# Kernel tuning notes

Measured on AMD Instinct MI355X. Metric: run time of the kernel, lower is better.

The kernel has to match this reference:

```python
"""Hybrid autoregressive decoder trunk: DEPTH layers of
  x = x + 1/2 * SwiGLU_1(RMSNorm(x))                         (macaron half-step before mixing)
  u = RMSNorm(x); z = u @ W_in   (columns partitioned among pooling, GLA, SSM and the 3 branch gates)
  y_pool = causal multi-scale pooling mixer (4 channel groups, trailing windows 2/4/8/16)
  y_gla  = chunked gated linear attention (4 heads, low-rank forget gate, output gate)
  y_ssm  = S5-style complex-diagonal SSM (groups of 16 channels, 64 complex states each) + GLU
  x = x + (sum_b sigmoid(gate_b(u)) * (y_b @ W_br[b])) @ W_out
  x = x + 1/2 * SwiGLU_2(RMSNorm(x))                         (macaron half-step after mixing)
followed by one final RMSNorm.
Input x: (BATCH, SEQ, D_MODEL) float32; output: (BATCH, SEQ, D_MODEL).
"""
import jax
import jax.numpy as jnp
from jax import lax
import numpy as np

D_MODEL = 2048
BATCH = 4
SEQ = 4096
DEPTH = 2

D_FF = ((8 * D_MODEL // 3 + 255) // 256) * 256
EPS = 1e-6
POOL_WIDTH = D_MODEL // 4
POOL_WINDOWS = (2, 4, 8, 16)
POOL_GROUP = POOL_WIDTH // len(POOL_WINDOWS)
GLA_HEADS = 4
GLA_WIDTH = D_MODEL // 2
GLA_DK = GLA_WIDTH // 2 // GLA_HEADS
GLA_DV = GLA_WIDTH // GLA_HEADS
GLA_GATE_RANK = 16
GLA_TAU = 16.0
GLA_CHUNK = 64
SSM_WIDTH = D_MODEL // 4
SSM_GROUP = 16
SSM_GROUPS = SSM_WIDTH // SSM_GROUP
SSM_STATE = 64
DT_MIN = 1e-3
DT_MAX = 1e-1
N_BRANCH = 3
MIX_WIDTH = POOL_WIDTH + GLA_WIDTH + SSM_WIDTH
IN_SIZES = (POOL_WIDTH, GLA_HEADS * GLA_DK, GLA_HEADS * GLA_DK, GLA_WIDTH, GLA_WIDTH,
            GLA_GATE_RANK, SSM_WIDTH, N_BRANCH * D_MODEL)
IN_WIDTH = sum(IN_SIZES)


def rms_norm(x, g):
    xf = x.astype(jnp.float32)
    y = xf * lax.rsqrt(jnp.mean(xf * xf, axis=-1, keepdims=True) + EPS)
    return (y * g.astype(jnp.float32)).astype(x.dtype)


def swiglu(x, w_gate, w_up, w_down):
    return (jax.nn.silu(x @ w_gate) * (x @ w_up)) @ w_down


def split_columns(z):
    idx = np.cumsum(IN_SIZES)[:-1].tolist()
    return jnp.split(z, idx, axis=-1)


def pool_mixer(x, w_group, scale):
    """x: (B,S,POOL_WIDTH). Per group: trailing mean over window w (cumulative-sum form,
    count excludes positions before the sequence start) minus the token, then a per-group
    linear map and a per-channel scale."""
    B, S, _ = x.shape
    xf = x.astype(jnp.float32).reshape(B, S, len(POOL_WINDOWS), POOL_GROUP)
    csum = jnp.cumsum(xf, axis=1)
    pos = jnp.arange(1, S + 1, dtype=jnp.float32)
    means = []
    for i, w in enumerate(POOL_WINDOWS):
        c = csum[:, :, i]
        lagged = jnp.pad(c, ((0, 0), (w, 0), (0, 0)))[:, :S]
        means.append((c - lagged) / jnp.minimum(pos, float(w))[:, None])
    mean = jnp.stack(means, axis=2)
    mixed = jnp.einsum('bsgc,gcd->bsgd', mean - xf, w_group.astype(jnp.float32))
    return (mixed.reshape(B, S, POOL_WIDTH) * scale.astype(jnp.float32)).astype(x.dtype)


def gla_mixer(q, k, v, r, gate_lr, w_gate2, gate_bias, norm_gain):
    """Chunked gated linear attention. q,k: (B,S,H*dk); v,r: (B,S,H*dv); gate_lr: (B,S,rank).
    S_t = diag(alpha_t) S_{t-1} + k_t^T v_t, o_t = q_t S_t, alpha_t = sigmoid(.)^(1/tau)."""
    B, S, _ = q.shape
    H, C = GLA_HEADS, GLA_CHUNK
    N = S // C
    f32 = jnp.float32
    log_a = jax.nn.log_sigmoid((gate_lr @ w_gate2 + gate_bias).astype(f32)) / GLA_TAU

    def chunks(t, d):
        return t.reshape(B, N, C, H, d).transpose(0, 3, 1, 2, 4)

    qc = chunks(q.astype(f32), GLA_DK) * (GLA_DK ** -0.5)
    kc = chunks(k.astype(f32), GLA_DK)
    vc = chunks(v.astype(f32), GLA_DV)
    bc = jnp.cumsum(chunks(log_a, GLA_DK), axis=3)
    b_last = bc[:, :, :, C - 1:C, :]
    b_mid = bc[:, :, :, C // 2 - 1:C // 2, :]
    causal = jnp.tril(jnp.ones((C, C), dtype=bool))
    scores = jnp.einsum('bhnid,bhnjd->bhnij', qc * jnp.exp(bc - b_mid), kc * jnp.exp(b_mid - bc))
    scores = jnp.where(causal, scores, 0.0)
    o_intra = jnp.einsum('bhnij,bhnjv->bhniv', scores, vc)
    q_dec = qc * jnp.exp(bc)
    kv = jnp.einsum('bhncd,bhncv->nbhdv', kc * jnp.exp(b_last - bc), vc)
    chunk_decay = jnp.exp(b_last[:, :, :, 0, :]).transpose(2, 0, 1, 3)

    def step(state, inp):
        dec, kv_n = inp
        return dec[..., None] * state + kv_n, state

    _, states = lax.scan(step, jnp.zeros((B, H, GLA_DK, GLA_DV), f32), (chunk_decay, kv))
    o_inter = jnp.einsum('bhncd,nbhdv->bhncv', q_dec, states)
    o = (o_intra + o_inter).transpose(0, 2, 3, 1, 4).reshape(B, S, H, GLA_DV)
    o = o * lax.rsqrt(jnp.mean(o * o, axis=-1, keepdims=True) + EPS)
    o = o.reshape(B, S, GLA_WIDTH) * norm_gain.astype(f32)
    return (o * jax.nn.silu(r.astype(f32))).astype(q.dtype)


def s5_mixer(x, a_re, a_im, log_dt, b_re, b_im, c_re, c_im, d, w_glu):
    """x: (B,S,SSM_WIDTH). Each group of 16 channels drives one 64-dim complex-diagonal state
    (MIMO). ZOH: A_bar = exp(dt*A), B_bar = (A_bar - 1)/A * B. y = Re(C h) + D x, then GLU."""
    B, S, _ = x.shape
    f32 = jnp.float32
    a_re, a_im = a_re.astype(f32), a_im.astype(f32)
    b_re, b_im = b_re.astype(f32), b_im.astype(f32)
    xf = x.astype(f32)
    xg = xf.reshape(B, S, SSM_GROUPS, SSM_GROUP)
    dt = jnp.exp(log_dt.astype(f32))[:, None]
    mag = jnp.exp(dt * a_re)
    ab_re = mag * jnp.cos(dt * a_im)
    ab_im = mag * jnp.sin(dt * a_im)
    den = a_re * a_re + a_im * a_im
    f_re = ((ab_re - 1.0) * a_re + ab_im * a_im) / den
    f_im = (ab_im * a_re - (ab_re - 1.0) * a_im) / den
    bb_re = f_re[..., None] * b_re - f_im[..., None] * b_im
    bb_im = f_re[..., None] * b_im + f_im[..., None] * b_re
    u_re = jnp.einsum('bsgh,gph->bsgp', xg, bb_re)
    u_im = jnp.einsum('bsgh,gph->bsgp', xg, bb_im)

    def combine(e1, e2):
        a1r, a1i, h1r, h1i = e1
        a2r, a2i, h2r, h2i = e2
        return (a2r * a1r - a2i * a1i, a2r * a1i + a2i * a1r,
                a2r * h1r - a2i * h1i + h2r, a2r * h1i + a2i * h1r + h2i)

    def scan_one(ur, ui):
        ar = jnp.broadcast_to(ab_re, ur.shape)
        ai = jnp.broadcast_to(ab_im, ur.shape)
        _, _, hr, hi = lax.associative_scan(combine, (ar, ai, ur, ui), axis=0)
        return hr, hi

    h_re, h_im = jax.vmap(scan_one)(u_re, u_im)
    y = (jnp.einsum('bsgp,ghp->bsgh', h_re, c_re.astype(f32))
         - jnp.einsum('bsgp,ghp->bsgh', h_im, c_im.astype(f32)))
    y = y.reshape(B, S, SSM_WIDTH) + d.astype(f32) * xf
    y = jax.nn.gelu(y)
    y = y * jax.nn.sigmoid(y @ w_glu.astype(f32))
    return y.astype(x.dtype)


def _normal(key, shape, std):
    return jax.random.normal(key, shape, jnp.float32) * std


def setup_inputs(seed: int = 0) -> dict:
    key = jax.random.key(seed)
    k = jax.random.split(key, 32)
    L, D, F = DEPTH, D_MODEL, D_FF
    G, P, HG = SSM_GROUPS, SSM_STATE, SSM_GROUP
    nq = len(POOL_WINDOWS)
    a_im = jnp.pi * jnp.arange(P, dtype=jnp.float32)
    return {
        'x': _normal(k[0], (BATCH, SEQ, D), 1.0),
        'ffn1_norm': 1.0 + _normal(k[1], (L, D), 0.02),
        'ffn1_w_gate': _normal(k[2], (L, D, F), D ** -0.5),
        'ffn1_w_up': _normal(k[3], (L, D, F), D ** -0.5),
        'ffn1_w_down': _normal(k[4], (L, F, D), F ** -0.5),
        'mix_norm': 1.0 + _normal(k[5], (L, D), 0.02),
        'w_in': _normal(k[6], (L, D, IN_WIDTH), D ** -0.5),
        'pool_w': _normal(k[7], (L, nq, POOL_GROUP, POOL_GROUP), POOL_GROUP ** -0.5),
        'pool_scale': 1.0 + _normal(k[8], (L, POOL_WIDTH), 0.1),
        'gla_w_gate2': _normal(k[9], (L, GLA_GATE_RANK, GLA_HEADS * GLA_DK), GLA_GATE_RANK ** -0.5),
        'gla_gate_bias': _normal(k[10], (L, GLA_HEADS * GLA_DK), 0.01),
        'gla_norm': 1.0 + _normal(k[11], (L, GLA_WIDTH), 0.02),
        'ssm_a_re': -0.5 + _normal(k[12], (L, G, P), 0.01),
        'ssm_a_im': a_im + _normal(k[13], (L, G, P), 0.01),
        'ssm_log_dt': jax.random.uniform(k[14], (L, G), jnp.float32,
                                         float(np.log(DT_MIN)), float(np.log(DT_MAX))),
        'ssm_b_re': _normal(k[15], (L, G, P, HG), (2 * HG) ** -0.5),
        'ssm_b_im': _normal(k[16], (L, G, P, HG), (2 * HG) ** -0.5),
        'ssm_c_re': _normal(k[17], (L, G, HG, P), (2 * P) ** -0.5),
        'ssm_c_im': _normal(k[18], (L, G, HG, P), (2 * P) ** -0.5),
        'ssm_d': _normal(k[19], (L, SSM_WIDTH), 1.0),
        'ssm_w_glu': _normal(k[20], (L, SSM_WIDTH, SSM_WIDTH), SSM_WIDTH ** -0.5),
        'w_branch': _normal(k[21], (L, MIX_WIDTH, D), (MIX_WIDTH // 2) ** -0.5),
        'w_out': _normal(k[22], (L, D, D), D ** -0.5),
        'ffn2_norm': 1.0 + _normal(k[23], (L, D), 0.02),
        'ffn2_w_gate': _normal(k[24], (L, D, F), D ** -0.5),
        'ffn2_w_up': _normal(k[25], (L, D, F), D ** -0.5),
        'ffn2_w_down': _normal(k[26], (L, F, D), F ** -0.5),
        'final_norm': 1.0 + _normal(k[27], (D,), 0.02),
    }


def reference(x, ffn1_norm, ffn1_w_gate, ffn1_w_up, ffn1_w_down, mix_norm, w_in,
              pool_w, pool_scale, gla_w_gate2, gla_gate_bias, gla_norm,
              ssm_a_re, ssm_a_im, ssm_log_dt, ssm_b_re, ssm_b_im, ssm_c_re, ssm_c_im,
              ssm_d, ssm_w_glu, w_branch, w_out,
              ffn2_norm, ffn2_w_gate, ffn2_w_up, ffn2_w_down, final_norm):
    B, S, D = x.shape
    p0, p1 = POOL_WIDTH, POOL_WIDTH + GLA_WIDTH
    for l in range(DEPTH):
        x = x + 0.5 * swiglu(rms_norm(x, ffn1_norm[l]), ffn1_w_gate[l], ffn1_w_up[l], ffn1_w_down[l])
        u = rms_norm(x, mix_norm[l])
        z = u @ w_in[l]
        p_in, q, k, v, r, g_lr, s_in, gate_logits = split_columns(z)
        y_pool = pool_mixer(p_in, pool_w[l], pool_scale[l])
        y_gla = gla_mixer(q, k, v, r, g_lr, gla_w_gate2[l], gla_gate_bias[l], gla_norm[l])
        y_ssm = s5_mixer(s_in, ssm_a_re[l], ssm_a_im[l], ssm_log_dt[l], ssm_b_re[l], ssm_b_im[l],
                         ssm_c_re[l], ssm_c_im[l], ssm_d[l], ssm_w_glu[l])
        gates = jax.nn.sigmoid(gate_logits.astype(jnp.float32)).astype(x.dtype).reshape(B, S, N_BRANCH, D)
        wb = w_branch[l]
        merged = (gates[:, :, 0] * (y_pool @ wb[:p0])
                  + gates[:, :, 1] * (y_gla @ wb[p0:p1])
                  + gates[:, :, 2] * (y_ssm @ wb[p1:]))
        x = x + merged @ w_out[l]
        x = x + 0.5 * swiglu(rms_norm(x, ffn2_norm[l]), ffn2_w_gate[l], ffn2_w_up[l], ffn2_w_down[l])
    return rms_norm(x, final_norm)
```

## Files before the change

### kernel.hip

```cpp
#include <hip/hip_runtime.h>
#include <hip/hip_cooperative_groups.h>
#include <cstdio>
#include <cstdint>
namespace cg = cooperative_groups;

#ifndef MK_MULTI_LAUNCH
#define MK_MULTI_LAUNCH 0
#endif

#define LAS __attribute__((address_space(3)))
typedef unsigned short bf16_t;
typedef short bf16x8 __attribute__((ext_vector_type(8)));
typedef float f32x4 __attribute__((ext_vector_type(4)));
typedef unsigned u32x4 __attribute__((ext_vector_type(4)));
typedef unsigned u32x2 __attribute__((ext_vector_type(2)));

constexpr int T = 16384, DM = 2048, FF = 5632, SEQ = 4096;
constexpr int ZW = 10240;
constexpr int ZC_POOL = 0, ZC_Q = 512, ZC_K = 1024, ZC_V = 1536, ZC_R = 2560, ZC_S = 3584, ZC_G = 4096;
constexpr int YC_GLA = 512, YC_SSM = 1536;
constexpr int INW = 10256;
constexpr float EPS = 1e-6f;

constexpr size_t MiB = 1u << 20;
// ... 48 lines not shown
#else
#define ST_OUT(p, v) (*(p) = (v))
#endif
#ifdef NT_OUT2
#define ST_OUT2(p, v) __builtin_nontemporal_store((v), (p))
#else
#define ST_OUT2(p, v) (*(p) = (v))
#endif
namespace pg8 {
constexpr int BM = 256, BK = 64, HALF = 128, HTB = HALF * BK * 2, STAGE_BYTES = 8 * HTB, NXCD = 8, WGM = PG8_WGM;
__host__ __device__ __forceinline__ int lds_byte(int r, int c) { const int st = (r >> 4) * 2 + (c >> 5), rr = r & 15, cc = c & 31, ob = rr * 64 + cc * 2; return st * 1024 + (ob ^ (((ob >> 9) & 1) << 5)); }
__host__ __device__ __forceinline__ void stage_rc(int b, int& R, int& C) { const int st = b / 1024, sb = b % 1024, swz = sb ^ (((sb >> 9) & 1) << 5); R = (st >> 1) * 16 + swz / 64; C = (st & 1) * 32 + (swz % 64) / 2; }
__host__ __device__ __forceinline__ int perm32(int rho) { const int n = rho >> 4, i = rho & 15; return 8 * (i >> 2) + 4 * n + (i & 3); }

struct Unit { int pm, pn, seg; };
struct Gemm { const bf16_t* A; const bf16_t* Bt; int M, N, K, lda, ldb; };

struct StaticOrder {
    static constexpr bool SEGMENTED = false;
    int nM, nN, nwg, G, c;
    __device__ __forceinline__ int koff(const Unit&) const { return 0; }
    __device__ __forceinline__ int nt(const Unit&) const { return 0; }
    __device__ void init(int M, int N, int G_, int c_) { nM = M / BM; nN = N / BM; nwg = nM * nN; G = G_; c = c_; }
    __device__ bool next(int i, Unit& u) const {
        const long L = (long)i * G + c; if (L >= nwg) return false;
        int wgid = (int)L; { const int q = nwg / NXCD, r = nwg % NXCD, xcd = wgid % NXCD, off = wgid / NXCD; wgid = (xcd < r ? xcd * (q + 1) : r * (q + 1) + (xcd - r) * q) + off; }
        const int nig = WGM * nN, gid = wgid / nig, fm = gid * WGM, gsz = (nM - fm) < WGM ? (nM - fm) : WGM;
        u.pm = fm + ((wgid % nig) % gsz); u.pn = (wgid % nig) / gsz; u.seg = 0; return true;
    }
};
struct BranchOrder : StaticOrder {
// ... 28 lines not shown
#define PG8_BAR __builtin_amdgcn_s_barrier()
#define PG8_SCHED __builtin_amdgcn_sched_barrier(0)
    Unit cur, nxt; int ui = 0;
    if (!S.next(0, cur)) return;
    f32x4 acc[2][2][4][2];
#pragma unroll
    for (int a = 0; a < 2; ++a)
#pragma unroll
        for (int b = 0; b < 2; ++b)
#pragma unroll
            for (int m = 0; m < 4; ++m)
#pragma unroll
                for (int n = 0; n < 2; ++n) acc[a][b][m][n] = (f32x4){0.f, 0.f, 0.f, 0.f};
    bf16x8 At[4][2], B0[2][2], B1[2][2];
    int nt = Sched::SEGMENTED ? S.nt(cur) : g.K / BK;
    const char* cA = (const char*)g.A + (size_t)cur.pm * tstepA + (size_t)S.koff(cur) * 2; const char* cB = (const char*)g.Bt + (size_t)cur.pn * tstepB + (size_t)S.koff(cur) * 2;
    PG8_STAGE(PG8_SB(0, 0), cB, voffB); PG8_STAGE(PG8_SB(0, 1), cB + hstepB, voffB); PG8_STAGE(PG8_SA(0, 0), cA, voffA); PG8_STAGE(PG8_SA(0, 1), cA + hstepA, voffA);
    if (wr == 1) PG8_BAR;
    PG8_WAIT_V(2); PG8_BAR;
    PG8_STAGE(PG8_SB(1, 0), cB + kstep, voffB); PG8_STAGE(PG8_SA(1, 0), cA + kstep, voffA); PG8_STAGE(PG8_SB(1, 1), cB + hstepB + kstep, voffB);
    PG8_WAIT_V(6); PG8_BAR;
    for (;;) {
        const bool has_next = S.next(ui + 1, nxt);
        const char* nA = has_next ? (const char*)g.A + (size_t)nxt.pm * tstepA + (size_t)S.koff(nxt) * 2 : cA; const char* nB = has_next ? (const char*)g.Bt + (size_t)nxt.pn * tstepB + (size_t)S.koff(nxt) * 2 : cB;
        for (int t = 0; t < nt; t += 2) {
            const bool last = (t == nt - 2);
            const char* a1 = cA + (size_t)(t + 1) * kstep;
            const char* a2 = last ? nA : cA + (size_t)(t + 2) * kstep; const char* b2 = last ? nB : cB + (size_t)(t + 2) * kstep;
            const char* a3 = a2 + kstep; const char* b3 = b2 + kstep;
            PG8_LDB(B0, 0, 0); PG8_LDB(B1, 0, 1); PG8_SCHED; PG8_LDA(At, 0, 0); PG8_STAGE(PG8_SA(1, 1), a1 + hstepA, voffA);
            PG8_WAIT_V(8); PG8_WAIT_L(0); PG8_BAR; PG8_MMA(0, 0, At, B0); PG8_MMA(0, 1, At, B1); PG8_BAR; PG8_SCHED;
            PG8_LDA(At, 0, 1); PG8_STAGE(PG8_SB(0, 0), b2, voffB); PG8_STAGE(PG8_SB(0, 1), b2 + hstepB, voffB); PG8_STAGE(PG8_SA(0, 0), a2, voffA);
            PG8_WAIT_V(8); PG8_WAIT_L(0); PG8_BAR; PG8_MMA(1, 0, At, B0); PG8_MMA(1, 1, At, B1); PG8_BAR; PG8_SCHED;
            PG8_LDB(B0, 1, 0); PG8_LDB(B1, 1, 1); PG8_SCHED; PG8_LDA(At, 1, 0); PG8_STAGE(PG8_SA(0, 1), a2 + hstepA, voffA);
            PG8_WAIT_V(8); PG8_WAIT_L(0); PG8_BAR; PG8_MMA(0, 0, At, B0); PG8_MMA(0, 1, At, B1); PG8_BAR; PG8_SCHED;
            PG8_LDA(At, 1, 1); PG8_STAGE(PG8_SB(1, 0), b3, voffB); PG8_STAGE(PG8_SB(1, 1), b3 + hstepB, voffB); PG8_STAGE(PG8_SA(1, 0), a3, voffA);
            PG8_WAIT_V(8); PG8_WAIT_L(0); PG8_BAR; PG8_MMA(1, 0, At, B0); PG8_MMA(1, 1, At, B1); PG8_BAR; PG8_SCHED;
        }
#ifndef NO_ALIGN
// ... 70 lines not shown
                const float rinv = rsqrtf((float)rss[row] * (1.f / (16777216.f * DM)) + EPS);
#pragma unroll
                for (int bj = 0; bj < 2; ++bj) {
                    float h[8];
#pragma unroll
                    for (int n = 0; n < 2; ++n)
#pragma unroll
                        for (int j = 0; j < 4; ++j) { const float v = acc[ai][bj][m][n][j] * rinv; h[n * 4 + j] = sg ? sigmoid_f(v) : v; }
                    u32x4 o; o.x = pk2(h[0], h[1]); o.y = pk2(h[2], h[3]); o.z = pk2(h[4], h[5]); o.w = pk2(h[6], h[7]);
                    ST_OUT((u32x4*)(dst + (size_t)row * pitch + bj * bjstep), o);
                }
            }
    }
};
struct EpiResid {
    const float* xin; float* xout; bf16_t* XB; unsigned long long* rssn; float scale;
    __device__ __forceinline__ void operator()(AccRef acc, const Unit& u, int wr, int wc, int fr, int fq) const {
        const int row0 = u.pm * BM + wr * 64 + fr, col0 = u.pn * BM + wc * 32 + 8 * fq;
#pragma unroll
        for (int ai = 0; ai < 2; ++ai)
#pragma unroll
            for (int m = 0; m < 4; ++m) {
                const int row = row0 + ai * HALF + m * 16;
                float ss = 0.f;
#pragma unroll
                for (int bj = 0; bj < 2; ++bj) {
                    const size_t off = (size_t)row * DM + col0 + bj * HALF;
                    f32x4 x0 = *(const f32x4*)(xin + off), x1 = *(const f32x4*)(xin + off + 4);
                    x0 = x0 + acc[ai][bj][m][0] * scale; x1 = x1 + acc[ai][bj][m][1] * scale;
                    ST_OUT2((f32x4*)(xout + off), x0); ST_OUT2((f32x4*)(xout + off + 4), x1);
                    u32x4 o; o.x = pk2(x0[0], x0[1]); o.y = pk2(x0[2], x0[3]); o.z = pk2(x1[0], x1[1]); o.w = pk2(x1[2], x1[3]);
                    ST_OUT2((u32x4*)(XB + off), o);
                    ss += x0[0] * x0[0] + x0[1] * x0[1] + x0[2] * x0[2] + x0[3] * x0[3] + x1[0] * x1[0] + x1[1] * x1[1] + x1[2] * x1[2] + x1[3] * x1[3];
                }
                ss += __shfl_xor(ss, 16); ss += __shfl_xor(ss, 32);
                if (fq == 0) atomicAdd(rssn + row, (unsigned long long)(ss * 16777216.f));
            }
    }
};
struct EpiBranch {
    const bf16_t* G0; bf16_t* MB;
    __device__ __forceinline__ void operator()(AccRef acc, const Unit& u, int wr, int wc, int fr, int fq) const {
        const int row0 = u.pm * BM + wr * 64 + fr, col0 = u.pn * BM + wc * 32 + 8 * fq;
        const bf16_t* G = G0 + u.seg * 2048; const bool accum = u.seg > 0;
#pragma unroll
        for (int ai = 0; ai < 2; ++ai)
#pragma unroll
// ... 251 lines not shown
            sum[4] += m * bflo(v[j].z); sum[5] += m * bfhi(v[j].z); sum[6] += m * bflo(v[j].w); sum[7] += m * bfhi(v[j].w); }
        const float inv = 1.f / (float)cnt;
        u32x4 o; o.x = pk2(sum[0] * inv - bflo(v[0].x), sum[1] * inv - bfhi(v[0].x)); o.y = pk2(sum[2] * inv - bflo(v[0].y), sum[3] * inv - bfhi(v[0].y));
        o.z = pk2(sum[4] * inv - bflo(v[0].z), sum[5] * inv - bfhi(v[0].z)); o.w = pk2(sum[6] * inv - bflo(v[0].w), sum[7] * inv - bfhi(v[0].w));
        *(u32x4*)(Y + (size_t)t * DM + c0) = o;
    }
}
__device__ __forceinline__ void phase_pool(const Args& a, int G) {
    const bf16_t* Z = (const bf16_t*)(a.ws + WS_Z); bf16_t* Y = (bf16_t*)(a.ws + WS_Y);
    pool_group<2>(Z, Y, 0, G); pool_group<4>(Z, Y, 128, G); pool_group<8>(Z, Y, 256, G); pool_group<16>(Z, Y, 384, G);
}

constexpr int OFF_BC = 0, OFF_QP = 32768, OFF_KP = 50176, OFF_OB = 0, OFF_QD = 67584, OFF_VT = 84992, OFF_PB = 121856, OFF_GL = 131072, OFF_TOT = 135168;
constexpr int PQ = 136, PV = 72, POB = 260;

__device__ __forceinline__ void gla_bc(const Args& a, int l, unsigned char* lds, int t0, int h) {
    const int tid = otid(), d = tid & 127, jq = tid >> 7;
    float* BC = (float*)(lds + OFF_BC); float* GL = (float*)(lds + OFF_GL); float* TOT = (float*)(lds + OFF_TOT);
    const float* GLR = (const float*)(a.ws + WS_GLR);
    const float* w2 = a.in[I_GW2] + (size_t)l * 16 * 512; const float* gb = a.in[I_GB] + (size_t)l * 512;
    for (int i = tid; i < 1024; i += 512) GL[i] = GLR[(size_t)t0 * 16 + i];
    float w[16];
#pragma unroll
    for (int r = 0; r < 16; ++r) w[r] = w2[r * 512 + h * 128 + d];
    const float bias = gb[h * 128 + d];
    __syncthreads();
    float run = 0.f;
#pragma unroll 4
    for (int jj = 0; jj < 16; ++jj) {
        const int j = jq * 16 + jj;
        float z = bias;
#pragma unroll
        for (int r = 0; r < 16; ++r) z += GL[j * 16 + r] * w[r];
        const float la = (fminf(z, 0.f) - __logf(1.f + __expf(-fabsf(z)))) * (1.f / 16.f);
        run += la; BC[j * 128 + d] = run;
    }
    TOT[jq * 128 + d] = run;
    __syncthreads();
    float off = 0.f;
    for (int q = 0; q < jq; ++q) off += TOT[q * 128 + d];
    if (jq > 0) {
#pragma unroll 4
        for (int jj = 0; jj < 16; ++jj) BC[(jq * 16 + jj) * 128 + d] += off;
    }
    __syncthreads();
}

__device__ __forceinline__ int tsw(int x, int j) { return x * PV + ((((j >> 3) ^ ((x >> 3) & 7)) << 3) | (j & 7)); }
__device__ __forceinline__ int tsc(int x, int c) { return x * PV + ((c ^ ((x >> 3) & 7)) << 3); }
__device__ __forceinline__ float bfe(const u32x4& v, int e) { const unsigned w = (e < 2) ? v.x : (e < 4) ? v.y : (e < 6) ? v.z : v.w; return (e & 1) ? bfhi(w) : bflo(w); }
__device__ __forceinline__ unsigned short bfr(const u32x4& v, int e) { const unsigned w = (e < 2) ? v.x : (e < 4) ? v.y : (e < 6) ? v.z : v.w; return (unsigned short)((e & 1) ? (w >> 16) : (w & 0xffffu)); }

__device__ __forceinline__ void gla_kv_unit(const Args& a, int l, unsigned char* lds, int unit) {
    const int tid = otid(), lane = tid & 63, wave = tid >> 6, r16 = lane & 15, quad = lane >> 4;
    const int bh = unit >> 6, n = unit & 63, b = bh >> 2, h = bh & 3, t0 = b * SEQ + n * 64;
    const bf16_t* Z = (const bf16_t*)(a.ws + WS_Z); bf16_t* KV = (bf16_t*)(a.ws + WS_KV); float* DEC = (float*)(a.ws + WS_DEC);
    u32x4 kreg[2], vreg[4];
#pragma unroll
    for (int i = 0; i < 2; ++i) { const int p = tid + 512 * i; kreg[i] = *(const u32x4*)(Z + (size_t)(t0 + (p >> 4)) * ZW + ZC_K + h * 128 + (p & 15) * 8); }
#pragma unroll
    for (int i = 0; i < 4; ++i) { const int p = tid + 512 * i; vreg[i] = *(const u32x4*)(Z + (size_t)(t0 + (p >> 5)) * ZW + ZC_V + h * 256 + (p & 31) * 8); }
    gla_bc(a, l, lds, t0, h);
    const float* BC = (const float*)(lds + OFF_BC); bf16_t* KTl = (bf16_t*)(lds + OFF_QP); bf16_t* VT = (bf16_t*)(lds + OFF_VT);
    {
        float* BCG = (float*)(a.ws + WS_BCG);
#pragma unroll
        for (int i = 0; i < 4; ++i) { const int p = tid + 512 * i, j = p >> 5, d0 = (p & 31) * 4; *(f32x4*)(BCG + (size_t)(t0 + j) * 512 + h * 128 + d0) = *(const f32x4*)(BC + j * 128 + d0); }
    }
#pragma unroll
    for (int i = 0; i < 2; ++i) {
        const int p = tid + 512 * i, j = p >> 4, d0 = (p & 15) * 8;
        const f32x4 bl0 = *(const f32x4*)(BC + 63 * 128 + d0), bl1 = *(const f32x4*)(BC + 63 * 128 + d0 + 4);
        const f32x4 bc0 = *(const f32x4*)(BC + j * 128 + d0), bc1 = *(const f32x4*)(BC + j * 128 + d0 + 4);
#pragma unroll
        for (int e = 0; e < 8; ++e) { const float bl = e < 4 ? bl0[e & 3] : bl1[e & 3], bc = e < 4 ? bc0[e & 3] : bc1[e & 3];
            KTl[tsw(d0 + e, j)] = (bf16_t)f2bf(bfe(kreg[i], e) * __expf(bl - bc)); }
    }
    if (tid < 128) DEC[(size_t)unit * 128 + tid] = __expf(BC[63 * 128 + tid]);
#pragma unroll
    for (int i = 0; i < 4; ++i) {
        const int p = tid + 512 * i, j = p >> 5, v0 = (p & 31) * 8;
#pragma unroll
        for (int e = 0; e < 8; ++e) VT[tsw(v0 + e, j)] = bfr(vreg[i], e);
    }
    __syncthreads();
    f32x4 acc[8][2];
#pragma unroll
    for (int i = 0; i < 8; ++i) { acc[i][0] = (f32x4){0.f, 0.f, 0.f, 0.f}; acc[i][1] = (f32x4){0.f, 0.f, 0.f, 0.f}; }
#pragma unroll
    for (int kb = 0; kb < 2; ++kb) {
        bf16x8 bf[2];
#pragma unroll
        for (int v2 = 0; v2 < 2; ++v2) bf[v2] = *(const bf16x8*)(VT + tsc((wave * 2 + v2) * 16 + r16, kb * 4 + quad));
#pragma unroll
        for (int db = 0; db < 8; ++db) { const bf16x8 af = *(const bf16x8*)(KTl + tsc(db * 16 + r16, kb * 4 + quad));
            acc[db][0] = mfma16(af, bf[0], acc[db][0]); acc[db][1] = mfma16(af, bf[1], acc[db][1]); }
    }
#pragma unroll
    for (int db = 0; db < 8; ++db)
// ... 7 lines not shown
    bf16_t* KV = (bf16_t*)(a.ws + WS_KV); const float* DEC = (const float*)(a.ws + WS_DEC); const ptrdiff_t dd = (ptrdiff_t)dst_off - (ptrdiff_t)WS_KV;
    for (int id = blockIdx.x * 512 + otid(); id < 16 * 256 * 32; id += G * 512) {
        const int bh = id >> 13, v = (id >> 5) & 255, d0 = (id & 31) * 4;
        float s0 = 0.f, s1 = 0.f, s2 = 0.f, s3 = 0.f;
#pragma unroll 8
        for (int n = 0; n < 64; ++n) {
            const int unit = bh * 64 + n;
            u32x2* p = (u32x2*)(KV + ((size_t)unit * 256 + v) * 128 + d0);
            const u32x2 kv = *p; const f32x4 dc = *(const f32x4*)(DEC + (size_t)unit * 128 + d0);
            u32x2 o; o.x = pk2(s0, s1); o.y = pk2(s2, s3); *(u32x2*)((char*)p + dd) = o;
            s0 = dc[0] * s0 + bflo(kv.x); s1 = dc[1] * s1 + bfhi(kv.x); s2 = dc[2] * s2 + bflo(kv.y); s3 = dc[3] * s3 + bfhi(kv.y);
        }
    }
}

__device__ __forceinline__ void gla_out_unit(const Args& a, int l, unsigned char* lds, int unit) {
    const int tid = otid(), lane = tid & 63, wave = tid >> 6, r16 = lane & 15, quad = lane >> 4;
    const int bh = unit >> 6, n = unit & 63, b = bh >> 2, h = bh & 3, t0 = b * SEQ + n * 64;
    const bf16_t* Z = (const bf16_t*)(a.ws + WS_Z); const bf16_t* KV = (const bf16_t*)(a.ws + WS_KV); bf16_t* Y = (bf16_t*)(a.ws + WS_Y);
    u32x4 qreg[2], kreg[2], vreg[4];
#pragma unroll
    for (int i = 0; i < 2; ++i) { const int p = tid + 512 * i; const bf16_t* rp = Z + (size_t)(t0 + (p >> 4)) * ZW + h * 128 + (p & 15) * 8;
        qreg[i] = *(const u32x4*)(rp + ZC_Q); kreg[i] = *(const u32x4*)(rp + ZC_K); }
#pragma unroll
    for (int i = 0; i < 4; ++i) { const int p = tid + 512 * i; vreg[i] = *(const u32x4*)(Z + (size_t)(t0 + (p >> 5)) * ZW + ZC_V + h * 256 + (p & 31) * 8); }
    const float* BCG = (const float*)(a.ws + WS_BCG);
    f32x4 bcr[2][2], bmr[2][2];
#pragma unroll
    for (int i = 0; i < 2; ++i) { const int p = tid + 512 * i, j = p >> 4, d0 = (p & 15) * 8;
        bcr[i][0] = *(const f32x4*)(BCG + (size_t)(t0 + j) * 512 + h * 128 + d0); bcr[i][1] = *(const f32x4*)(BCG + (size_t)(t0 + j) * 512 + h * 128 + d0 + 4);
        bmr[i][0] = *(const f32x4*)(BCG + (size_t)(t0 + 31) * 512 + h * 128 + d0); bmr[i][1] = *(const f32x4*)(BCG + (size_t)(t0 + 31) * 512 + h * 128 + d0 + 4); }
    bf16_t* QP = (bf16_t*)(lds + OFF_QP); bf16_t* KP = (bf16_t*)(lds + OFF_KP); bf16_t* QD = (bf16_t*)(lds + OFF_QD); bf16_t* VT = (bf16_t*)(lds + OFF_VT); bf16_t* PB = (bf16_t*)(lds + OFF_PB);
    float* OB = (float*)(lds + OFF_OB);
#pragma unroll
    for (int i = 0; i < 2; ++i) {
        const int p = tid + 512 * i, j = p >> 4, d0 = (p & 15) * 8;
        const f32x4 bm0 = bmr[i][0], bm1 = bmr[i][1];
        const f32x4 bc0 = bcr[i][0], bc1 = bcr[i][1];
        float qp[8], kp[8], qd[8];
#pragma unroll
        for (int e = 0; e < 8; ++e) { const float bm = e < 4 ? bm0[e & 3] : bm1[e & 3], bc = e < 4 ? bc0[e & 3] : bc1[e & 3];
            const float qv = bfe(qreg[i], e) * 0.08838834764831845f, kv = bfe(kreg[i], e);
            qp[e] = qv * __expf(bc - bm); kp[e] = kv * __expf(bm - bc); qd[e] = qv * __expf(bc); }
        u32x4 o; o.x = pk2(qp[0], qp[1]); o.y = pk2(qp[2], qp[3]); o.z = pk2(qp[4], qp[5]); o.w = pk2(qp[6], qp[7]); *(u32x4*)(QP + j * PQ + d0) = o;
        o.x = pk2(kp[0], kp[1]); o.y = pk2(kp[2], kp[3]); o.z = pk2(kp[4], kp[5]); o.w = pk2(kp[6], kp[7]); *(u32x4*)(KP + j * PQ + d0) = o;
        o.x = pk2(qd[0], qd[1]); o.y = pk2(qd[2], qd[3]); o.z = pk2(qd[4], qd[5]); o.w = pk2(qd[6], qd[7]); *(u32x4*)(QD + j * PQ + d0) = o;
    }
#pragma unroll
    for (int i = 0; i < 4; ++i) {
        const int p = tid + 512 * i, j = p >> 5, v0 = (p & 31) * 8;
#pragma unroll
        for (int e = 0; e < 8; ++e) VT[tsw(v0 + e, j)] = bfr(vreg[i], e);
    }
    bf16x8 bfk[4][2];
#pragma unroll
    for (int kb = 0; kb < 4; ++kb)
#pragma unroll
        for (int v2 = 0; v2 < 2; ++v2) bfk[kb][v2] = *(const bf16x8*)(KV + ((size_t)unit * 256 + (wave * 2 + v2) * 16 + r16) * 128 + kb * 32 + quad * 8);
    u32x2 rv8[8];
#pragma unroll
    for (int rr = 0; rr < 8; ++rr) rv8[rr] = *(const u32x2*)(Z + (size_t)(t0 + wave * 8 + rr) * ZW + ZC_R + h * 256 + lane * 4);
    __syncthreads();
    {
        const int ib = wave >> 1;
#pragma unroll
        for (int jbi = 0; jbi < 2; ++jbi) {
            const int jb = (wave & 1) * 2 + jbi;
            f32x4 sc = (f32x4){0.f, 0.f, 0.f, 0.f};
            if (jb <= ib) {
#pragma unroll
                for (int kb = 0; kb < 4; ++kb) sc = mfma16(*(const bf16x8*)(QP + (ib * 16 + r16) * PQ + kb * 32 + quad * 8), *(const bf16x8*)(KP + (jb * 16 + r16) * PQ + kb * 32 + quad * 8), sc);
            }
#pragma unroll
            for (int i = 0; i < 4; ++i) { const int row = ib * 16 + quad * 4 + i, col = jb * 16 + r16; PB[row * PV + col] = (bf16_t)f2bf(col <= row ? sc[i] : 0.f); }
        }
    }
// ... 32 lines not shown
            const f32x4 v = *(const f32x4*)(OB + i * POB + lane * 4);
            const float ss = wave_sum(v[0] * v[0] + v[1] * v[1] + v[2] * v[2] + v[3] * v[3]);
            const float rinv = rsqrtf(ss * (1.f / 256.f) + EPS);
            const u32x2 rv = rv8[rr];
            const float r0 = bflo(rv.x), r1 = bfhi(rv.x), r2 = bflo(rv.y), r3 = bfhi(rv.y);
            u32x2 o; o.x = pk2(v[0] * rinv * gain[0] * r0 * sigmoid_f(r0), v[1] * rinv * gain[1] * r1 * sigmoid_f(r1));
            o.y = pk2(v[2] * rinv * gain[2] * r2 * sigmoid_f(r2), v[3] * rinv * gain[3] * r3 * sigmoid_f(r3));
            *(u32x2*)(Y + (size_t)(t0 + i) * DM + YC_GLA + h * 256 + lane * 4) = o;
        }
    }
    __syncthreads();
}

__device__ __forceinline__ void ssm_end_unit(const Args& a, int unit) {
    const int tid = otid(), lane = tid & 63, wave = tid >> 6, r16 = lane & 15, quad = lane >> 4;
    const int g = unit >> 2, rb = unit & 3;
    const bf16_t* XS = (const bf16_t*)(a.ws + WS_XS); const bf16_t* MET = (const bf16_t*)(a.ws + WS_MET); float* E = (float*)(a.ws + WS_E);
    const int crow = rb * 64 + (wave & 3) * 16, qg = (wave >> 2) * 64;
    const int ch = (quad & 1) * 8, jo = quad >> 1;
    f32x4 acc[4];
#pragma unroll
    for (int i = 0; i < 4; ++i) acc[i] = (f32x4){0.f, 0.f, 0.f, 0.f};
    const bf16_t* ap = XS + ((size_t)g * T + (crow + r16) * 64 + jo) * 16 + ch;
    const bf16_t* bp = MET + ((size_t)(g * 128 + qg + r16) * 64 + jo) * 16 + ch;
#pragma unroll 4
    for (int kb = 0; kb < 32; ++kb) {
        const bf16x8 af = *(const bf16x8*)(ap + (size_t)kb * 2 * 16);
#pragma unroll
        for (int nb = 0; nb < 4; ++nb) acc[nb] = mfma16(af, *(const bf16x8*)(bp + (size_t)nb * 16 * 1024 + kb * 32), acc[nb]);
    }
#pragma unroll
    for (int nb = 0; nb < 4; ++nb)
#pragma unroll
        for (int i = 0; i < 4; ++i) E[((size_t)(crow + quad * 4 + i) * 32 + g) * 128 + qg + nb * 16 + r16] = acc[nb][i];
}
__device__ __forceinline__ void ssm_scan(const Args& a, int id) {
    const int b = id >> 11, g = (id >> 6) & 31, p = id & 63;
    const float* E = (const float*)(a.ws + WS_E); bf16_t* HC = (bf16_t*)(a.ws + WS_HC); const float* L64 = (const float*)(a.ws + WS_L64);
    const float lr = L64[(g * 64 + p) * 2], li = L64[(g * 64 + p) * 2 + 1];
    float hr = 0.f, hi = 0.f;
#pragma unroll 8
    for (int n = 0; n < 64; ++n) {
        const size_t base = ((size_t)(b * 64 + n) * 32 + g) * 128;
        HC[base + p] = (bf16_t)f2bf(hr); HC[base + 64 + p] = (bf16_t)f2bf(hi);
        const float er = E[base + p], ei = E[base + 64 + p];
        const float nr = lr * hr - li * hi + er, ni = lr * hi + li * hr + ei;
        hr = nr; hi = ni;
// ... 146 lines not shown
        const int l = ph / PH_PER_LAYER, k = ph % PH_PER_LAYER;
#ifdef PROBE_K
        for (int rep = 0; rep < ((k == PROBE_K) ? 2 : 1); ++rep) {
        if (rep) xcd_barrier(bar);
#endif
        if (k == 0) {
#ifndef NO_PREP
            phase_prep(a, l, lds, G);
#endif
        } else if (k == 1 || k == 10) {
            const int second = (k == 10);
            pg8::Gemm g{(const bf16_t*)(ws + WS_XB), (const bf16_t*)(ws + (second ? WS_W2U : WS_W1U)), T, 2 * FF, DM, DM, DM};
            pg8::StaticOrder S; S.init(T, 2 * FF, G, (int)blockIdx.x);
            pg8::EpiFfnUp E{(bf16_t*)(ws + WS_Z), rssb + (size_t)(3 * l + (second ? 2 : 0)) * T};
            pg8::gemm_phase(ldsl, g, S, E);
        } else if (k == 2 || k == 11) {
            const int second = (k == 11);
            pg8::Gemm g{(const bf16_t*)(ws + WS_Z), (const bf16_t*)(ws + (second ? WS_W2D : WS_W1D)), T, DM, FF, FF, FF};
            pg8::StaticOrder S; S.init(T, DM, G, (int)blockIdx.x);
            const float* xin = (l == 0 && !second) ? a.in[I_X] : a.out;
            pg8::EpiResid E{xin, a.out, (bf16_t*)(ws + WS_XB), rssb + (size_t)(3 * l + (second ? 3 : 1)) * T, 0.5f};
            pg8::gemm_phase(ldsl, g, S, E);
        } else if (k == 3) {
            pg8::Gemm g{(const bf16_t*)(ws + WS_XB), (const bf16_t*)(ws + WS_WIN), T, ZW, DM, DM, DM};
            pg8::StaticOrder S; S.init(T, ZW, G, (int)blockIdx.x);
            pg8::EpiWin E{(bf16_t*)(ws + WS_Z), rssb + (size_t)(3 * l + 1) * T, (bf16_t*)(ws + WS_XS)};
            pg8::gemm_phase(ldsl, g, S, E);
#ifndef NO_GLR
            phase_glr(a, rssb + (size_t)(3 * l + 1) * T, G);
#endif
        } else if (k == 4) {
#ifndef NO_GLA
            for (int u = blockIdx.x; u < 1024; u += G) gla_kv_unit(a, l, lds, u);
#ifdef PROBE_GLA1
            for (int u = blockIdx.x; u < 1024; u += G) gla_kv_unit(a, l, lds, u);
#endif
#endif
#ifndef NO_SSM
            for (int u = G - 1 - (int)blockIdx.x; u < 128; u += G) ssm_end_unit(a, u);
#endif
#ifndef NO_POOL
            phase_pool(a, G);
#endif
        } else if (k == 5) {
#ifndef NO_GLA
#ifdef PROBE_SCAN
            gla_scan(a, G, WS_MB);
#endif
            gla_scan(a, G);
#endif
#ifndef NO_SSM
            { const int id = (G - 1 - (int)blockIdx.x) * 512 + otid(); if (id < 8192) ssm_scan(a, id); }
#endif
        } else if (k == 6) {
#ifndef NO_GLA
            for (int u = blockIdx.x; u < 1024; u += G) gla_out_unit(a, l, lds, u);
#ifdef PROBE_GLA3
            for (int u = blockIdx.x; u < 1024; u += G) gla_out_unit(a, l, lds, u);
#endif
#endif
#ifndef NO_SSM
            ssm_out_unit(a, (int)blockIdx.x); ssm_out_unit(a, 256 + ((int)blockIdx.x ^ 15));
#ifdef PROBE_SSM3
            for (int u = blockIdx.x; u < 512; u += G) ssm_out_unit(a, u);
#endif
#endif
        } else if (k == 7) {
            pg8::Gemm g{(const bf16_t*)(ws + WS_YS), (const bf16_t*)(ws + WS_WGLU), T, 512, 512, 512, 512};
            pg8::StaticOrder S; S.init(T, 512, G, (int)blockIdx.x);
            pg8::EpiGlu E{(const bf16_t*)(ws + WS_YS), (bf16_t*)(ws + WS_Y)};
            pg8::gemm_phase(ldsl, g, S, E);
        } else if (k == 8) {
            const bf16_t* Y = (const bf16_t*)(ws + WS_Y); const bf16_t* Wb = (const bf16_t*)(ws + WS_WBR); const bf16_t* Zg = (const bf16_t*)(ws + WS_Z) + ZC_G;
            pg8::BranchOrder S; S.init(T, DM, G, (int)blockIdx.x);
            pg8::Gemm g{Y, Wb, T, DM, DM, DM, DM}; pg8::EpiBranch E{Zg, (bf16_t*)(ws + WS_MB)};
            pg8::gemm_phase(ldsl, g, S, E);
        } else if (k == 9) {
            pg8::Gemm g{(const bf16_t*)(ws + WS_MB), (const bf16_t*)(ws + WS_WO), T, DM, DM, DM, DM};
            pg8::StaticOrder S; S.init(T, DM, G, (int)blockIdx.x);
            pg8::EpiResid E{a.out, a.out, (bf16_t*)(ws + WS_XB), rssb + (size_t)(3 * l + 2) * T, 1.0f};
            pg8::gemm_phase(ldsl, g, S, E);
        }
#ifdef PROBE_K
        }
#endif
    }
}

extern "C" void kernel_launch(void* const* d_in, const int* in_sizes, int n_in, void* d_out, int out_size, void* d_ws, size_t ws_size, hipStream_t stream) {
    static int grid = 0;
    if (grid == 0) {
        if (n_in != 28 || in_sizes[0] != T * DM || out_size != T * DM || ws_size < WS_END) {
            fprintf(stderr, "kernel_launch: unexpected problem (n_in %d, in0 %d, out %d, ws %zu, need %zu)\n", n_in, n_in > 0 ? in_sizes[0] : -1, out_size, ws_size, (size_t)WS_END);
            grid = -1; return;
        }
// ... 29 lines not shown
```

Measured before the change: 6.896 ms.

## Prefetch GLA unit inputs, rebalance SSM end units, offload GLA tail into GLU phase

The GLA kv and out phases now prefetch the next unit's K/V/Q and gate inputs into registers while the current unit computes. Per-head gate weights are hoisted out of the per-unit loop. The SSM end-state work is split into 256 smaller units, one per block. The last 256 GLA output units are moved into the small GLU GEMM phase, run by blocks beyond the 128 that GEMM uses, to balance load. The bf16 copy of the residual is skipped on the final FFN epilogue where nothing reads it. The changes raise register pressure and assume a fixed grid size of at least 256 blocks.

```diff
diff --git a/kernel.hip b/kernel.hip
--- a/kernel.hip
+++ b/kernel.hip
@@ -86,7 +86,7 @@
 __host__ __device__ __forceinline__ int perm32(int rho) { const int n = rho >> 4, i = rho & 15; return 8 * (i >> 2) + 4 * n + (i & 3); }
 
 struct Unit { int pm, pn, seg; };
-struct Gemm { const bf16_t* A; const bf16_t* Bt; int M, N, K, lda, ldb; };
+struct Gemm { const bf16_t* A; const bf16_t* Bt; int M, N, K, lda, ldb; int fix = 0; };
 
 struct StaticOrder {
     static constexpr bool SEGMENTED = false;
@@ -145,7 +145,7 @@
                 for (int n = 0; n < 2; ++n) acc[a][b][m][n] = (f32x4){0.f, 0.f, 0.f, 0.f};
     bf16x8 At[4][2], B0[2][2], B1[2][2];
     int nt = Sched::SEGMENTED ? S.nt(cur) : g.K / BK;
-    const char* cA = (const char*)g.A + (size_t)cur.pm * tstepA + (size_t)S.koff(cur) * 2; const char* cB = (const char*)g.Bt + (size_t)cur.pn * tstepB + (size_t)S.koff(cur) * 2;
+    const char* cA = (const char*)g.A + (size_t)(g.fix ? 0 : cur.pm) * tstepA + (size_t)S.koff(cur) * 2; const char* cB = (const char*)g.Bt + (size_t)(g.fix ? 0 : cur.pn) * tstepB + (size_t)S.koff(cur) * 2;
     PG8_STAGE(PG8_SB(0, 0), cB, voffB); PG8_STAGE(PG8_SB(0, 1), cB + hstepB, voffB); PG8_STAGE(PG8_SA(0, 0), cA, voffA); PG8_STAGE(PG8_SA(0, 1), cA + hstepA, voffA);
     if (wr == 1) PG8_BAR;
     PG8_WAIT_V(2); PG8_BAR;
@@ -153,7 +153,7 @@
     PG8_WAIT_V(6); PG8_BAR;
     for (;;) {
         const bool has_next = S.next(ui + 1, nxt);
-        const char* nA = has_next ? (const char*)g.A + (size_t)nxt.pm * tstepA + (size_t)S.koff(nxt) * 2 : cA; const char* nB = has_next ? (const char*)g.Bt + (size_t)nxt.pn * tstepB + (size_t)S.koff(nxt) * 2 : cB;
+        const char* nA = has_next ? (const char*)g.A + (size_t)(g.fix ? 0 : nxt.pm) * tstepA + (size_t)S.koff(nxt) * 2 : cA; const char* nB = has_next ? (const char*)g.Bt + (size_t)(g.fix ? 0 : nxt.pn) * tstepB + (size_t)S.koff(nxt) * 2 : cB;
         for (int t = 0; t < nt; t += 2) {
             const bool last = (t == nt - 2);
             const char* a1 = cA + (size_t)(t + 1) * kstep;
@@ -254,7 +254,7 @@
     }
 };
 struct EpiResid {
-    const float* xin; float* xout; bf16_t* XB; unsigned long long* rssn; float scale;
+    const float* xin; float* xout; bf16_t* XB; unsigned long long* rssn; float scale; int wxb;
     __device__ __forceinline__ void operator()(AccRef acc, const Unit& u, int wr, int wc, int fr, int fq) const {
         const int row0 = u.pm * BM + wr * 64 + fr, col0 = u.pn * BM + wc * 32 + 8 * fq;
 #pragma unroll
@@ -270,7 +270,7 @@
                     x0 = x0 + acc[ai][bj][m][0] * scale; x1 = x1 + acc[ai][bj][m][1] * scale;
                     ST_OUT2((f32x4*)(xout + off), x0); ST_OUT2((f32x4*)(xout + off + 4), x1);
                     u32x4 o; o.x = pk2(x0[0], x0[1]); o.y = pk2(x0[2], x0[3]); o.z = pk2(x1[0], x1[1]); o.w = pk2(x1[2], x1[3]);
-                    ST_OUT2((u32x4*)(XB + off), o);
+                    if (wxb) ST_OUT2((u32x4*)(XB + off), o);
                     ss += x0[0] * x0[0] + x0[1] * x0[1] + x0[2] * x0[2] + x0[3] * x0[3] + x1[0] * x1[0] + x1[1] * x1[1] + x1[2] * x1[2] + x1[3] * x1[3];
                 }
                 ss += __shfl_xor(ss, 16); ss += __shfl_xor(ss, 32);
@@ -552,16 +552,10 @@
 constexpr int OFF_BC = 0, OFF_QP = 32768, OFF_KP = 50176, OFF_OB = 0, OFF_QD = 67584, OFF_VT = 84992, OFF_PB = 121856, OFF_GL = 131072, OFF_TOT = 135168;
 constexpr int PQ = 136, PV = 72, POB = 260;
 
-__device__ __forceinline__ void gla_bc(const Args& a, int l, unsigned char* lds, int t0, int h) {
-    const int tid = otid(), d = tid & 127, jq = tid >> 7;
+__device__ __forceinline__ void gla_bc(unsigned char* lds, int tid, const float (&gl)[2], const float (&w)[16], float bias) {
+    const int d = tid & 127, jq = tid >> 7;
     float* BC = (float*)(lds + OFF_BC); float* GL = (float*)(lds + OFF_GL); float* TOT = (float*)(lds + OFF_TOT);
-    const float* GLR = (const float*)(a.ws + WS_GLR);
-    const float* w2 = a.in[I_GW2] + (size_t)l * 16 * 512; const float* gb = a.in[I_GB] + (size_t)l * 512;
-    for (int i = tid; i < 1024; i += 512) GL[i] = GLR[(size_t)t0 * 16 + i];
-    float w[16];
-#pragma unroll
-    for (int r = 0; r < 16; ++r) w[r] = w2[r * 512 + h * 128 + d];
-    const float bias = gb[h * 128 + d];
+    GL[tid] = gl[0]; GL[tid + 512] = gl[1];
     __syncthreads();
     float run = 0.f;
 #pragma unroll 4
@@ -589,16 +583,26 @@
 __device__ __forceinline__ float bfe(const u32x4& v, int e) { const unsigned w = (e < 2) ? v.x : (e < 4) ? v.y : (e < 6) ? v.z : v.w; return (e & 1) ? bfhi(w) : bflo(w); }
 __device__ __forceinline__ unsigned short bfr(const u32x4& v, int e) { const unsigned w = (e < 2) ? v.x : (e < 4) ? v.y : (e < 6) ? v.z : v.w; return (unsigned short)((e & 1) ? (w >> 16) : (w & 0xffffu)); }
 
-__device__ __forceinline__ void gla_kv_unit(const Args& a, int l, unsigned char* lds, int unit) {
-    const int tid = otid(), lane = tid & 63, wave = tid >> 6, r16 = lane & 15, quad = lane >> 4;
+struct KvIn { u32x4 k[2], v[4]; float gl[2]; };
+__device__ __forceinline__ void gla_kv_load(const Args& a, int unit, int tid, KvIn& r) {
     const int bh = unit >> 6, n = unit & 63, b = bh >> 2, h = bh & 3, t0 = b * SEQ + n * 64;
-    const bf16_t* Z = (const bf16_t*)(a.ws + WS_Z); bf16_t* KV = (bf16_t*)(a.ws + WS_KV); float* DEC = (float*)(a.ws + WS_DEC);
+    const bf16_t* Z = (const bf16_t*)(a.ws + WS_Z); const float* GLR = (const float*)(a.ws + WS_GLR);
+    r.gl[0] = GLR[(size_t)t0 * 16 + tid]; r.gl[1] = GLR[(size_t)t0 * 16 + tid + 512];
+#pragma unroll
+    for (int i = 0; i < 2; ++i) { const int p = tid + 512 * i; r.k[i] = *(const u32x4*)(Z + (size_t)(t0 + (p >> 4)) * ZW + ZC_K + h * 128 + (p & 15) * 8); }
+#pragma unroll
+    for (int i = 0; i < 4; ++i) { const int p = tid + 512 * i; r.v[i] = *(const u32x4*)(Z + (size_t)(t0 + (p >> 5)) * ZW + ZC_V + h * 256 + (p & 31) * 8); }
+}
+__device__ __forceinline__ void gla_kv_unit(const Args& a, unsigned char* lds, int unit, int next, int tid, KvIn& in, const float (&w)[16], float bias) {
+    const int lane = tid & 63, wave = tid >> 6, r16 = lane & 15, quad = lane >> 4;
+    const int bh = unit >> 6, n = unit & 63, b = bh >> 2, h = bh & 3, t0 = b * SEQ + n * 64;
+    bf16_t* KV = (bf16_t*)(a.ws + WS_KV); float* DEC = (float*)(a.ws + WS_DEC);
+    gla_bc(lds, tid, in.gl, w, bias);
     u32x4 kreg[2], vreg[4];
 #pragma unroll
-    for (int i = 0; i < 2; ++i) { const int p = tid + 512 * i; kreg[i] = *(const u32x4*)(Z + (size_t)(t0 + (p >> 4)) * ZW + ZC_K + h * 128 + (p & 15) * 8); }
-#pragma unroll
-    for (int i = 0; i < 4; ++i) { const int p = tid + 512 * i; vreg[i] = *(const u32x4*)(Z + (size_t)(t0 + (p >> 5)) * ZW + ZC_V + h * 256 + (p & 31) * 8); }
-    gla_bc(a, l, lds, t0, h);
+    for (int i = 0; i < 2; ++i) kreg[i] = in.k[i];
+#pragma unroll
+    for (int i = 0; i < 4; ++i) vreg[i] = in.v[i];
     const float* BC = (const float*)(lds + OFF_BC); bf16_t* KTl = (bf16_t*)(lds + OFF_QP); bf16_t* VT = (bf16_t*)(lds + OFF_VT);
     {
         float* BCG = (float*)(a.ws + WS_BCG);
@@ -621,6 +625,7 @@
 #pragma unroll
         for (int e = 0; e < 8; ++e) VT[tsw(v0 + e, j)] = bfr(vreg[i], e);
     }
+    if (next >= 0) gla_kv_load(a, next, tid, in);
     __syncthreads();
     f32x4 acc[8][2];
 #pragma unroll
@@ -658,22 +663,27 @@
     }
 }
 
-__device__ __forceinline__ void gla_out_unit(const Args& a, int l, unsigned char* lds, int unit) {
-    const int tid = otid(), lane = tid & 63, wave = tid >> 6, r16 = lane & 15, quad = lane >> 4;
+struct OutIn { u32x4 q[2], k[2], v[4]; f32x4 bc[2][2], bm[2][2]; };
+__device__ __forceinline__ void gla_out_load(const Args& a, int unit, int tid, OutIn& r) {
+    const int bh = unit >> 6, n = unit & 63, b = bh >> 2, h = bh & 3, t0 = b * SEQ + n * 64;
+    const bf16_t* Z = (const bf16_t*)(a.ws + WS_Z); const float* BCG = (const float*)(a.ws + WS_BCG);
+#pragma unroll
+    for (int i = 0; i < 2; ++i) { const int p = tid + 512 * i, j = p >> 4, d0 = (p & 15) * 8; const bf16_t* rp = Z + (size_t)(t0 + j) * ZW + h * 128 + d0;
+        r.q[i] = *(const u32x4*)(rp + ZC_Q); r.k[i] = *(const u32x4*)(rp + ZC_K);
+        r.bc[i][0] = *(const f32x4*)(BCG + (size_t)(t0 + j) * 512 + h * 128 + d0); r.bc[i][1] = *(const f32x4*)(BCG + (size_t)(t0 + j) * 512 + h * 128 + d0 + 4);
+        r.bm[i][0] = *(const f32x4*)(BCG + (size_t)(t0 + 31) * 512 + h * 128 + d0); r.bm[i][1] = *(const f32x4*)(BCG + (size_t)(t0 + 31) * 512 + h * 128 + d0 + 4); }
+#pragma unroll
+    for (int i = 0; i < 4; ++i) { const int p = tid + 512 * i; r.v[i] = *(const u32x4*)(Z + (size_t)(t0 + (p >> 5)) * ZW + ZC_V + h * 256 + (p & 31) * 8); }
+}
+__device__ __forceinline__ void gla_out_unit(const Args& a, int l, unsigned char* lds, int unit, int next, int tid, OutIn& in) {
+    const int lane = tid & 63, wave = tid >> 6, r16 = lane & 15, quad = lane >> 4;
     const int bh = unit >> 6, n = unit & 63, b = bh >> 2, h = bh & 3, t0 = b * SEQ + n * 64;
     const bf16_t* Z = (const bf16_t*)(a.ws + WS_Z); const bf16_t* KV = (const bf16_t*)(a.ws + WS_KV); bf16_t* Y = (bf16_t*)(a.ws + WS_Y);
-    u32x4 qreg[2], kreg[2], vreg[4];
-#pragma unroll
-    for (int i = 0; i < 2; ++i) { const int p = tid + 512 * i; const bf16_t* rp = Z + (size_t)(t0 + (p >> 4)) * ZW + h * 128 + (p & 15) * 8;
-        qreg[i] = *(const u32x4*)(rp + ZC_Q); kreg[i] = *(const u32x4*)(rp + ZC_K); }
-#pragma unroll
-    for (int i = 0; i < 4; ++i) { const int p = tid + 512 * i; vreg[i] = *(const u32x4*)(Z + (size_t)(t0 + (p >> 5)) * ZW + ZC_V + h * 256 + (p & 31) * 8); }
-    const float* BCG = (const float*)(a.ws + WS_BCG);
-    f32x4 bcr[2][2], bmr[2][2];
-#pragma unroll
-    for (int i = 0; i < 2; ++i) { const int p = tid + 512 * i, j = p >> 4, d0 = (p & 15) * 8;
-        bcr[i][0] = *(const f32x4*)(BCG + (size_t)(t0 + j) * 512 + h * 128 + d0); bcr[i][1] = *(const f32x4*)(BCG + (size_t)(t0 + j) * 512 + h * 128 + d0 + 4);
-        bmr[i][0] = *(const f32x4*)(BCG + (size_t)(t0 + 31) * 512 + h * 128 + d0); bmr[i][1] = *(const f32x4*)(BCG + (size_t)(t0 + 31) * 512 + h * 128 + d0 + 4); }
+    u32x4 qreg[2], kreg[2], vreg[4]; f32x4 bcr[2][2], bmr[2][2];
+#pragma unroll
+    for (int i = 0; i < 2; ++i) { qreg[i] = in.q[i]; kreg[i] = in.k[i]; bcr[i][0] = in.bc[i][0]; bcr[i][1] = in.bc[i][1]; bmr[i][0] = in.bm[i][0]; bmr[i][1] = in.bm[i][1]; }
+#pragma unroll
+    for (int i = 0; i < 4; ++i) vreg[i] = in.v[i];
     bf16_t* QP = (bf16_t*)(lds + OFF_QP); bf16_t* KP = (bf16_t*)(lds + OFF_KP); bf16_t* QD = (bf16_t*)(lds + OFF_QD); bf16_t* VT = (bf16_t*)(lds + OFF_VT); bf16_t* PB = (bf16_t*)(lds + OFF_PB);
     float* OB = (float*)(lds + OFF_OB);
 #pragma unroll
@@ -704,6 +714,7 @@
     u32x2 rv8[8];
 #pragma unroll
     for (int rr = 0; rr < 8; ++rr) rv8[rr] = *(const u32x2*)(Z + (size_t)(t0 + wave * 8 + rr) * ZW + ZC_R + h * 256 + lane * 4);
+    if (next >= 0) gla_out_load(a, next, tid, in);
     __syncthreads();
     {
         const int ib = wave >> 1;
@@ -766,23 +777,23 @@
 
 __device__ __forceinline__ void ssm_end_unit(const Args& a, int unit) {
     const int tid = otid(), lane = tid & 63, wave = tid >> 6, r16 = lane & 15, quad = lane >> 4;
-    const int g = unit >> 2, rb = unit & 3;
+    const int g = unit >> 3, rb = unit & 7;
     const bf16_t* XS = (const bf16_t*)(a.ws + WS_XS); const bf16_t* MET = (const bf16_t*)(a.ws + WS_MET); float* E = (float*)(a.ws + WS_E);
-    const int crow = rb * 64 + (wave & 3) * 16, qg = (wave >> 2) * 64;
+    const int crow = rb * 32 + (wave & 1) * 16, qg = (wave >> 1) * 32;
     const int ch = (quad & 1) * 8, jo = quad >> 1;
-    f32x4 acc[4];
-#pragma unroll
-    for (int i = 0; i < 4; ++i) acc[i] = (f32x4){0.f, 0.f, 0.f, 0.f};
+    f32x4 acc[2];
+#pragma unroll
+    for (int i = 0; i < 2; ++i) acc[i] = (f32x4){0.f, 0.f, 0.f, 0.f};
     const bf16_t* ap = XS + ((size_t)g * T + (crow + r16) * 64 + jo) * 16 + ch;
     const bf16_t* bp = MET + ((size_t)(g * 128 + qg + r16) * 64 + jo) * 16 + ch;
-#pragma unroll 4
+#pragma unroll 8
     for (int kb = 0; kb < 32; ++kb) {
         const bf16x8 af = *(const bf16x8*)(ap + (size_t)kb * 2 * 16);
 #pragma unroll
-        for (int nb = 0; nb < 4; ++nb) acc[nb] = mfma16(af, *(const bf16x8*)(bp + (size_t)nb * 16 * 1024 + kb * 32), acc[nb]);
-    }
-#pragma unroll
-    for (int nb = 0; nb < 4; ++nb)
+        for (int nb = 0; nb < 2; ++nb) acc[nb] = mfma16(af, *(const bf16x8*)(bp + (size_t)nb * 16 * 1024 + kb * 32), acc[nb]);
+    }
+#pragma unroll
+    for (int nb = 0; nb < 2; ++nb)
 #pragma unroll
         for (int i = 0; i < 4; ++i) E[((size_t)(crow + quad * 4 + i) * 32 + g) * 128 + qg + nb * 16 + r16] = acc[nb][i];
 }
@@ -959,12 +970,15 @@
             pg8::StaticOrder S; S.init(T, 2 * FF, G, (int)blockIdx.x);
             pg8::EpiFfnUp E{(bf16_t*)(ws + WS_Z), rssb + (size_t)(3 * l + (second ? 2 : 0)) * T};
             pg8::gemm_phase(ldsl, g, S, E);
+#ifdef PROBE_FFNUP
+            if (!second) { xcd_barrier(bar); pg8::Gemm g2 = g; g2.fix = PROBE_FFNUP - 1; pg8::EpiFfnUp E2{(bf16_t*)(ws + WS_Y), E.rss}; pg8::gemm_phase(ldsl, g2, S, E2); }
+#endif
         } else if (k == 2 || k == 11) {
             const int second = (k == 11);
             pg8::Gemm g{(const bf16_t*)(ws + WS_Z), (const bf16_t*)(ws + (second ? WS_W2D : WS_W1D)), T, DM, FF, FF, FF};
             pg8::StaticOrder S; S.init(T, DM, G, (int)blockIdx.x);
             const float* xin = (l == 0 && !second) ? a.in[I_X] : a.out;
-            pg8::EpiResid E{xin, a.out, (bf16_t*)(ws + WS_XB), rssb + (size_t)(3 * l + (second ? 3 : 1)) * T, 0.5f};
+            pg8::EpiResid E{xin, a.out, (bf16_t*)(ws + WS_XB), rssb + (size_t)(3 * l + (second ? 3 : 1)) * T, 0.5f, !(l == 1 && second)};
             pg8::gemm_phase(ldsl, g, S, E);
         } else if (k == 3) {
             pg8::Gemm g{(const bf16_t*)(ws + WS_XB), (const bf16_t*)(ws + WS_WIN), T, ZW, DM, DM, DM};
@@ -976,13 +990,19 @@
 #endif
         } else if (k == 4) {
 #ifndef NO_GLA
-            for (int u = blockIdx.x; u < 1024; u += G) gla_kv_unit(a, l, lds, u);
-#ifdef PROBE_GLA1
-            for (int u = blockIdx.x; u < 1024; u += G) gla_kv_unit(a, l, lds, u);
-#endif
+            {
+                const int tid = otid(), hh = ((int)blockIdx.x >> 6) & 3;
+                const float* w2 = a.in[I_GW2] + (size_t)l * 16 * 512; const float* gb = a.in[I_GB] + (size_t)l * 512;
+                float w[16];
+#pragma unroll
+                for (int r = 0; r < 16; ++r) w[r] = w2[r * 512 + hh * 128 + (tid & 127)];
+                const float bias = gb[hh * 128 + (tid & 127)];
+                KvIn in; gla_kv_load(a, (int)blockIdx.x, tid, in);
+                for (int u = blockIdx.x; u < 1024; u += G) gla_kv_unit(a, lds, u, (u + G < 1024) ? u + G : -1, tid, in, w, bias);
+            }
 #endif
 #ifndef NO_SSM
-            for (int u = G - 1 - (int)blockIdx.x; u < 128; u += G) ssm_end_unit(a, u);
+            ssm_end_unit(a, (int)blockIdx.x);
 #endif
 #ifndef NO_POOL
             phase_pool(a, G);
@@ -999,10 +1019,11 @@
 #endif
         } else if (k == 6) {
 #ifndef NO_GLA
-            for (int u = blockIdx.x; u < 1024; u += G) gla_out_unit(a, l, lds, u);
-#ifdef PROBE_GLA3
-            for (int u = blockIdx.x; u < 1024; u += G) gla_out_unit(a, l, lds, u);
-#endif
+            {
+                const int tid = otid();
+                OutIn in; gla_out_load(a, (int)blockIdx.x, tid, in);
+                for (int u = blockIdx.x; u < 768; u += G) gla_out_unit(a, l, lds, u, (u + G < 768) ? u + G : -1, tid, in);
+            }
 #endif
 #ifndef NO_SSM
             ssm_out_unit(a, (int)blockIdx.x); ssm_out_unit(a, 256 + ((int)blockIdx.x ^ 15));
@@ -1015,6 +1036,13 @@
             pg8::StaticOrder S; S.init(T, 512, G, (int)blockIdx.x);
             pg8::EpiGlu E{(const bf16_t*)(ws + WS_YS), (bf16_t*)(ws + WS_Y)};
             pg8::gemm_phase(ldsl, g, S, E);
+#ifndef NO_GLA
+            if (blockIdx.x >= 128) {
+                const int tid = otid(), u0 = 768 + ((int)blockIdx.x - 128) * 2;
+                OutIn in; gla_out_load(a, u0, tid, in);
+                gla_out_unit(a, l, lds, u0, u0 + 1, tid, in); gla_out_unit(a, l, lds, u0 + 1, -1, tid, in);
+            }
+#endif
         } else if (k == 8) {
             const bf16_t* Y = (const bf16_t*)(ws + WS_Y); const bf16_t* Wb = (const bf16_t*)(ws + WS_WBR); const bf16_t* Zg = (const bf16_t*)(ws + WS_Z) + ZC_G;
             pg8::BranchOrder S; S.init(T, DM, G, (int)blockIdx.x);
@@ -1023,7 +1051,7 @@
         } else if (k == 9) {
             pg8::Gemm g{(const bf16_t*)(ws + WS_MB), (const bf16_t*)(ws + WS_WO), T, DM, DM, DM, DM};
             pg8::StaticOrder S; S.init(T, DM, G, (int)blockIdx.x);
-            pg8::EpiResid E{a.out, a.out, (bf16_t*)(ws + WS_XB), rssb + (size_t)(3 * l + 2) * T, 1.0f};
+            pg8::EpiResid E{a.out, a.out, (bf16_t*)(ws + WS_XB), rssb + (size_t)(3 * l + 2) * T, 1.0f, 1};
             pg8::gemm_phase(ldsl, g, S, E);
         }
 #ifdef PROBE_K
```

Measured after the change: 6.842 ms. About the same (-0.8%).
